# Optimization experiments

Hardware: AMD Instinct MI355X
Metric: run time of the kernel (lower is better)

The kernel has to match this reference:

```python
import math
import jax, jax.numpy as jnp
from jax import lax

D_MODEL = 1024
BATCH = 16
SEQ = 2048
DEPTH = 2
DEC_BATCH = 8
DEC_SEQ = 2048

HY_WIDTH = D_MODEL // 2
HY_ORDER = 2
FILT_EMB = 33
FILT_BANDS = (FILT_EMB - 1) // 2
FILT_HIDDEN = 64
DECAY_TARGET = 1e-2
FAST_DECAY_PCT = 0.3
SLOW_DECAY_PCT = 1.5
N_DIR = 2
HEAD_DIM = 64
N_Q_HEADS = (D_MODEL // 2) // HEAD_DIM
N_KV_HEADS = 2
GQA_GROUP = N_Q_HEADS // N_KV_HEADS
WINDOW = 128
BLOCK = 128
ROPE_THETA = 10000.0
ATTN_WIDTH = N_Q_HEADS * HEAD_DIM
KV_WIDTH = N_KV_HEADS * HEAD_DIM
HY_COLS = (HY_ORDER + 1) * HY_WIDTH
IN_COLS = HY_COLS + ATTN_WIDTH + 2 * KV_WIDTH + 2 * D_MODEL
SPLITS = (HY_COLS, HY_COLS + ATTN_WIDTH, HY_COLS + ATTN_WIDTH + KV_WIDTH,
          HY_COLS + ATTN_WIDTH + 2 * KV_WIDTH, HY_COLS + ATTN_WIDTH + 2 * KV_WIDTH + D_MODEL)
PEER_HEADS = 8
N_KEYS = 128
N_EXPERTS = N_KEYS * N_KEYS
PEER_TOPK = 16
PEER_QDIM = 256
PEER_HALF = PEER_QDIM // 2
PEER_CHUNK = 128
EPS = 1e-6


def rmsnorm(x, gain):
    x32 = x.astype(jnp.float32)
    y = x32 * lax.rsqrt(jnp.mean(x32 * x32, axis=-1, keepdims=True) + EPS)
    return y.astype(x.dtype) * gain


def rope(x):
    L = x.shape[1]
    inv = ROPE_THETA ** (-jnp.arange(0, HEAD_DIM, 2, dtype=jnp.float32) / HEAD_DIM)
    ang = jnp.arange(L, dtype=jnp.float32)[:, None] * inv[None, :]
    cos = jnp.cos(ang)[None, :, None, :]
    sin = jnp.sin(ang)[None, :, None, :]
    x32 = x.astype(jnp.float32)
    x1, x2 = x32[..., :HEAD_DIM // 2], x32[..., HEAD_DIM // 2:]
    return jnp.concatenate([x1 * cos - x2 * sin, x2 * cos + x1 * sin], axis=-1).astype(x.dtype)


def implicit_filters(L, w1, b1, freq, w2, b2, w3):
    f32 = jnp.float32
    t = jnp.linspace(0.0, 1.0, L, dtype=f32)[:, None]
    w = 2.0 * math.pi * jnp.arange(L, dtype=f32)[:, None] / L
    bands = jnp.linspace(1e-4, FILT_BANDS - 1, FILT_BANDS, dtype=f32)[None, :]
    z = jnp.concatenate([t, jnp.cos(bands * w), -jnp.sin(bands * w)], axis=-1)
    fr = freq.astype(f32)
    a = jnp.sin(fr * (z @ w1.astype(f32) + b1.astype(f32)))
    a = jnp.sin(fr * (a @ w2.astype(f32) + b2.astype(f32)))
    hf = (a @ w3.astype(f32)).reshape(L, HY_ORDER, N_DIR, HY_WIDTH)
    max_decay = math.log(DECAY_TARGET) / FAST_DECAY_PCT
    min_decay = math.log(DECAY_TARGET) / SLOW_DECAY_PCT
    deltas = jnp.linspace(min_decay, max_decay, HY_WIDTH, dtype=f32)
    hf = hf * jnp.exp(-t * jnp.abs(deltas))[:, None, None, :]
    h_full = jnp.concatenate([hf[:, :, 0], jnp.zeros((1, HY_ORDER, HY_WIDTH), f32), hf[:0:-1, :, 1]], axis=0)
    return jnp.fft.rfft(h_full, axis=0)


def fftconv(u, Hf, bias):
    L = u.shape[1]
    u32 = u.astype(jnp.float32)
    U = jnp.fft.rfft(u32, n=2 * L, axis=1)
    y = jnp.fft.irfft(U * Hf[None], n=2 * L, axis=1)[:, :L]
    return (y + u32 * bias.astype(jnp.float32)).astype(u.dtype)


def window_attention(q, k, v, sink):
    B, L = q.shape[0], q.shape[1]
    nb = L // BLOCK
    qb = q.reshape(B, nb, BLOCK, N_KV_HEADS, GQA_GROUP, HEAD_DIM)
    pad = ((0, 0), (BLOCK, BLOCK), (0, 0), (0, 0))
    kp = jnp.pad(k, pad).reshape(B, nb + 2, BLOCK, N_KV_HEADS, HEAD_DIM)
    vp = jnp.pad(v, pad).reshape(B, nb + 2, BLOCK, N_KV_HEADS, HEAD_DIM)
    kb = jnp.concatenate([kp[:, :-2], kp[:, 1:-1], kp[:, 2:]], axis=2)
    vb = jnp.concatenate([vp[:, :-2], vp[:, 1:-1], vp[:, 2:]], axis=2)
    s = jnp.einsum('bnqkgd,bnjkd->bnkgqj', qb, kb).astype(jnp.float32) * (HEAD_DIM ** -0.5)
    blk = jnp.arange(nb)[:, None, None] * BLOCK
    qpos = blk + jnp.arange(BLOCK)[None, :, None]
    kpos = blk - BLOCK + jnp.arange(3 * BLOCK)[None, None, :]
    valid = (jnp.abs(kpos - qpos) <= WINDOW) & (kpos >= 0) & (kpos < L)
    s = jnp.where(valid[None, :, None, None], s, -jnp.inf)
    sk = sink.astype(jnp.float32).reshape(N_KV_HEADS, GQA_GROUP)[None, None, :, :, None, None]
    m = jnp.maximum(jnp.max(s, axis=-1, keepdims=True), sk)
    p = jnp.exp(s - m)
    p = p / (jnp.sum(p, axis=-1, keepdims=True) + jnp.exp(sk - m))
    o = jnp.einsum('bnkgqj,bnjkd->bnqkgd', p.astype(v.dtype), vb)
    return o.reshape(B, L, ATTN_WIDTH)


def token_mixer(h, w_in, conv_w, conv_b, f_w1, f_b1, f_freq, f_w2, f_b2, f_w3, f_bias,
                q_gain, k_gain, sink, w_pa, w_pb, w_out):
    B, L, _ = h.shape
    z = h @ w_in
    hy, q, k, v, ga, gb = jnp.split(z, SPLITS, axis=-1)
    hp = jnp.pad(hy, ((0, 0), (1, 1), (0, 0)))
    hy = hp[:, :-2] * conv_w[0] + hp[:, 1:-1] * conv_w[1] + hp[:, 2:] * conv_w[2] + conv_b
    v0, x1, x2 = jnp.split(hy, HY_ORDER + 1, axis=-1)
    Hf = implicit_filters(L, f_w1, f_b1, f_freq, f_w2, f_b2, f_w3)
    zz = x1 * fftconv(v0, Hf[:, 0], f_bias[0])
    ya = x2 * fftconv(zz, Hf[:, 1], f_bias[1])
    q = rope(rmsnorm(q.reshape(B, L, N_Q_HEADS, HEAD_DIM), q_gain))
    k = rope(rmsnorm(k.reshape(B, L, N_KV_HEADS, HEAD_DIM), k_gain))
    v = v.reshape(B, L, N_KV_HEADS, HEAD_DIM)
    yb = window_attention(q, k, v, sink)
    merged = jax.nn.sigmoid(ga) * (ya @ w_pa) + jax.nn.sigmoid(gb) * (yb @ w_pb)
    return merged @ w_out


def peer(h, wq, k1, k2, u_tab, v_tab):
    B, L, D = h.shape
    T = B * L
    ht = h.reshape(T, D)
    q = (ht @ wq).reshape(T, PEER_HEADS, PEER_QDIM)
    s1 = jnp.einsum('thd,nd->thn', q[..., :PEER_HALF], k1).astype(jnp.float32)
    s2 = jnp.einsum('thd,nd->thn', q[..., PEER_HALF:], k2).astype(jnp.float32)
    v1, i1 = lax.top_k(s1, PEER_TOPK)
    v2, i2 = lax.top_k(s2, PEER_TOPK)
    cand = (v1[..., :, None] + v2[..., None, :]).reshape(T, PEER_HEADS, PEER_TOPK * PEER_TOPK)
    vs, ic = lax.top_k(cand, PEER_TOPK)
    e1 = jnp.take_along_axis(i1, ic // PEER_TOPK, axis=-1)
    e2 = jnp.take_along_axis(i2, ic % PEER_TOPK, axis=-1)
    idx = e1 * N_KEYS + e2
    g = jax.nn.softmax(vs, axis=-1).astype(h.dtype)
    nc = T // PEER_CHUNK

    def chunk(args):
        xc, ec, gc = args
        a = jnp.einsum('td,thkd->thk', xc, u_tab[ec])
        w = gc * jax.nn.gelu(a, approximate=False)
        return jnp.einsum('thk,thkd->td', w, v_tab[ec])

    y = lax.map(chunk, (ht.reshape(nc, PEER_CHUNK, D),
                        idx.reshape(nc, PEER_CHUNK, PEER_HEADS, PEER_TOPK),
                        g.reshape(nc, PEER_CHUNK, PEER_HEADS, PEER_TOPK)))
    return y.reshape(B, L, D)


def trunk(x, c, w_mod, b_mod, g_norm1, g_norm2, w_in, conv_w, conv_b, f_w1, f_b1, f_freq, f_w2, f_b2, f_w3,
          f_bias, q_gain, k_gain, sink, w_pa, w_pb, w_out, peer_wq, peer_k1, peer_k2, peer_u, peer_v):
    for l in range(DEPTH):
        mod = jax.nn.silu(c) @ w_mod[l] + b_mod[l]
        sh1, sc1, gt1, sh2, sc2, gt2 = [m[:, None, :] for m in jnp.split(mod, 6, axis=-1)]
        h = rmsnorm(x, g_norm1[l]) * (1.0 + sc1) + sh1
        x = x + gt1 * token_mixer(h, w_in[l], conv_w[l], conv_b[l], f_w1[l], f_b1[l], f_freq[l], f_w2[l],
                                  f_b2[l], f_w3[l], f_bias[l], q_gain[l], k_gain[l], sink[l],
                                  w_pa[l], w_pb[l], w_out[l])
        h = rmsnorm(x, g_norm2[l]) * (1.0 + sc2) + sh2
        x = x + gt2 * peer(h, peer_wq[l], peer_k1[l], peer_k2[l], peer_u[l], peer_v[l])
    return x


def setup_inputs(seed: int = 0) -> dict:
    key = jax.random.key(seed)
    ks = iter(jax.random.split(key, 32))
    f32 = jnp.float32

    def nrm(shape, scale):
        return jax.random.normal(next(ks), shape, f32) * scale

    def gain(shape):
        return 1.0 + nrm(shape, 0.02)

    D = D_MODEL
    return {
        'x_prompt': nrm((BATCH, SEQ, D), 1.0),
        'x_sample': nrm((DEC_BATCH, DEC_SEQ, D), 1.0),
        'c_prompt': nrm((BATCH, D), 1.0),
        'c_sample': nrm((DEC_BATCH, D), 1.0),
        'w_mod': nrm((DEPTH, D, 6 * D), 0.5 * D ** -0.5),
        'b_mod': nrm((DEPTH, 6 * D), 0.02),
        'g_norm1': gain((DEPTH, D)),
        'g_norm2': gain((DEPTH, D)),
        'w_in': nrm((DEPTH, D, IN_COLS), D ** -0.5),
        'conv_w': nrm((DEPTH, 3, HY_COLS), 3 ** -0.5),
        'conv_b': nrm((DEPTH, HY_COLS), 0.02),
        'f_w1': nrm((DEPTH, FILT_EMB, FILT_HIDDEN), FILT_EMB ** -0.5),
        'f_b1': nrm((DEPTH, FILT_HIDDEN), 0.02),
        'f_freq': gain((DEPTH, FILT_HIDDEN)),
        'f_w2': nrm((DEPTH, FILT_HIDDEN, FILT_HIDDEN), FILT_HIDDEN ** -0.5),
        'f_b2': nrm((DEPTH, FILT_HIDDEN), 0.02),
        'f_w3': nrm((DEPTH, FILT_HIDDEN, HY_ORDER * N_DIR * HY_WIDTH), 0.02),
        'f_bias': nrm((DEPTH, HY_ORDER, HY_WIDTH), 0.5),
        'q_gain': gain((DEPTH, HEAD_DIM)),
        'k_gain': gain((DEPTH, HEAD_DIM)),
        'sink': nrm((DEPTH, N_Q_HEADS), 0.5),
        'w_pa': nrm((DEPTH, HY_WIDTH, D), HY_WIDTH ** -0.5),
        'w_pb': nrm((DEPTH, ATTN_WIDTH, D), ATTN_WIDTH ** -0.5),
        'w_out': nrm((DEPTH, D, D), D ** -0.5),
        'peer_wq': nrm((DEPTH, D, PEER_HEADS * PEER_QDIM), D ** -0.5),
        'peer_k1': nrm((DEPTH, N_KEYS, PEER_HALF), PEER_HALF ** -0.5),
        'peer_k2': nrm((DEPTH, N_KEYS, PEER_HALF), PEER_HALF ** -0.5),
        'peer_u': nrm((DEPTH, N_EXPERTS, D), D ** -0.5),
        'peer_v': nrm((DEPTH, N_EXPERTS, D), PEER_HEADS ** -0.5),
    }


def reference(x_prompt, x_sample, c_prompt, c_sample, w_mod, b_mod, g_norm1, g_norm2, w_in, conv_w, conv_b,
              f_w1, f_b1, f_freq, f_w2, f_b2, f_w3, f_bias, q_gain, k_gain, sink, w_pa, w_pb, w_out,
              peer_wq, peer_k1, peer_k2, peer_u, peer_v):
    y_prompt = trunk(x_prompt, c_prompt, w_mod, b_mod, g_norm1, g_norm2, w_in, conv_w, conv_b, f_w1, f_b1,
                     f_freq, f_w2, f_b2, f_w3, f_bias, q_gain, k_gain, sink, w_pa, w_pb, w_out,
                     peer_wq, peer_k1, peer_k2, peer_u, peer_v)
    y_sample = trunk(x_sample, c_sample, w_mod, b_mod, g_norm1, g_norm2, w_in, conv_w, conv_b, f_w1, f_b1,
                     f_freq, f_w2, f_b2, f_w3, f_bias, q_gain, k_gain, sink, w_pa, w_pb, w_out,
                     peer_wq, peer_k1, peer_k2, peer_u, peer_v)
    return (y_prompt, y_sample)
```

## Files before the change

### kernel.hip

```cpp
#include <hip/hip_runtime.h>
#include <hip/hip_bf16.h>
#include <hip/hip_cooperative_groups.h>
#include <cstdio>
#include <cstdint>
namespace cg = cooperative_groups;

typedef unsigned short bf16_t;
using bf16x8 = __attribute__((ext_vector_type(8))) short;
using f32x16 = __attribute__((ext_vector_type(16))) float;

constexpr int DM = 1024;
constexpr int NB = 24;
constexpr int SEQ = 2048;
constexpr int NTOK = NB * SEQ;
constexpr int NBP = 16;
constexpr int INC = 4352;
constexpr int HYC = 1536;
constexpr int HYW = 512;
constexpr int QKVC = 768;
constexpr int TM = 192;
constexpr int NTILE = NTOK / TM;
constexpr int NTHR = 512;
constexpr int NEXP = 16384;
constexpr int SMEM_BYTES = 155648;
#ifndef REP_DE
#define REP_DE 1
#endif
#ifndef REP_C
#define REP_C 1
#endif
#ifndef REP_G
#define REP_G 1
#endif
#ifndef REP_I1
#define REP_I1 1
#endif
#ifndef REP_P0
#define REP_P0 1
#endif

struct Params {
  const float *x_prompt, *x_sample, *c_prompt, *c_sample, *w_mod, *b_mod, *g1, *g2, *w_in, *conv_w, *conv_b;
  const float *f_w1, *f_b1, *f_freq, *f_w2, *f_b2, *f_w3, *f_bias, *q_gain, *k_gain, *sink, *w_pa, *w_pb, *w_out;
  const float *peer_wq, *peer_k1, *peer_k2, *peer_u, *peer_v;
  float* out;
  bf16_t *WinT, *WpaT, *WpbT, *WoutT, *WcT, *Gf, *zT, *zqkv, *yaT, *yb, *hbuf, *merged, *yatok;
  unsigned char *tabU8, *tabV8;
  unsigned short* pidx;
  bf16_t* wbuf;
  float *pg, *pgu, *mod, *rope, *sclU, *sclV, *apart;
  unsigned* wq;
};

__device__ __forceinline__ float bf2f(bf16_t v) { return __uint_as_float(((unsigned)v) << 16); }
__device__ __forceinline__ bf16_t f2bf(float f) {
  unsigned u = __float_as_uint(f);
  u += 0x7FFFu + ((u >> 16) & 1u);
// ... 243 lines not shown
  float* wqs = (float*)smem;
  float* ks = wqs + 64 * 129;
  const int tid = otid();
  const float* wq = p.peer_wq + (size_t)l * DM * 2048;
  const float* kk = ((ph & 1) ? p.peer_k2 : p.peer_k1) + (size_t)l * 128 * 128;
  __syncthreads();
  for (int e = tid; e < 64 * 128; e += NTHR) {
    int r = e >> 7, d = e & 127;
    wqs[r * 129 + d] = wq[(size_t)(kt * 64 + r) * 2048 + ph * 128 + d];
  }
  for (int e = tid; e < 128 * 128; e += NTHR) {
    int r = e >> 7, d = e & 127;
    ks[r * 129 + d] = kk[r * 128 + d];
  }
  __syncthreads();
  const int key = tid & 127, k0 = (tid >> 7) * 16;
  float acc[16];
#pragma unroll
  for (int i = 0; i < 16; ++i) acc[i] = 0.f;
  for (int d = 0; d < 128; ++d) {
    float kv = ks[key * 129 + d];
#pragma unroll
    for (int i = 0; i < 16; ++i) acc[i] += wqs[(k0 + i) * 129 + d] * kv;
  }
  bf16_t* dst = p.WcT + ((size_t)l * 2048 + ph * 128 + key) * DM + kt * 64 + k0;
  uint4 o0, o1;
  o0.x = pack2(acc[0], acc[1]); o0.y = pack2(acc[2], acc[3]); o0.z = pack2(acc[4], acc[5]); o0.w = pack2(acc[6], acc[7]);
  o1.x = pack2(acc[8], acc[9]); o1.y = pack2(acc[10], acc[11]); o1.z = pack2(acc[12], acc[13]); o1.w = pack2(acc[14], acc[15]);
  *(uint4*)dst = o0; *(uint4*)(dst + 8) = o1;
}

__device__ void p0_mod_item(const Params& p, int l, int cc, char* smem) {
  float* sc = (float*)smem;
  const int tid = otid();
  __syncthreads();
  for (int e = tid; e < NB * DM; e += NTHR) {
    int b = e >> 10, k = e & 1023;
    float v = crow(p, b)[k];
    sc[k * 24 + b] = v / (1.f + __expf(-v));
  }
  __syncthreads();
  const int n = cc * 512 + tid;
  float acc[24];
#pragma unroll
  for (int b = 0; b < 24; ++b) acc[b] = 0.f;
  const float* wm = p.w_mod + (size_t)l * DM * 6144 + n;
  for (int k0 = 0; k0 < DM; k0 += 8) {
    float wv[8];
#pragma unroll
    for (int j = 0; j < 8; ++j) wv[j] = wm[(size_t)(k0 + j) * 6144];
#pragma unroll
    for (int j = 0; j < 8; ++j) {
      const float4* s4 = (const float4*)(sc + (k0 + j) * 24);
#pragma unroll
      for (int q = 0; q < 6; ++q) {
        float4 s = s4[q];
        acc[q * 4 + 0] += s.x * wv[j]; acc[q * 4 + 1] += s.y * wv[j]; acc[q * 4 + 2] += s.z * wv[j]; acc[q * 4 + 3] += s.w * wv[j];
      }
    }
  }
  const float bm = p.b_mod[l * 6144 + n];
#pragma unroll
  for (int b = 0; b < 24; ++b) p.mod[((size_t)l * NB + b) * 6144 + n] = acc[b] + bm;
}

__device__ void p0_filter_item(const Params& p, int l, int tc, char* smem) {
  float* feat = (float*)smem;
  float* a1 = feat + 32 * 33;
  float* a2 = a1 + 32 * 64;
  bf16_t* stage = (bf16_t*)(a2 + 32 * 64);
  const int tid = otid();
  const int t0 = tc * 32;
  __syncthreads();
  for (int e = tid; e < 32 * 33; e += NTHR) {
    int pp = e / 33, f = e % 33;
    int ti = t0 + pp;
    float v;
    if (f == 0) v = (float)ti / (float)(SEQ - 1);
    else {
      int bi = (f - 1) & 15;
      float band = 1e-4f + (float)bi * ((15.f - 1e-4f) / 15.f);
      float wv = 2.0f * 3.14159265358979323846f * (float)ti / (float)SEQ;
      float arg = band * wv;
      v = (f <= 16) ? cosf(arg) : -sinf(arg);
    }
    feat[pp * 33 + f] = v;
  }
  __syncthreads();
  const float* w1 = p.f_w1 + l * 33 * 64; const float* b1 = p.f_b1 + l * 64; const float* fq = p.f_freq + l * 64;
  const float* w2 = p.f_w2 + l * 64 * 64; const float* b2 = p.f_b2 + l * 64;
  for (int e = tid; e < 32 * 64; e += NTHR) {
    int pp = e >> 6, j = e & 63;
    float s = b1[j];
    for (int f = 0; f < 33; ++f) s += feat[pp * 33 + f] * w1[f * 64 + j];
    a1[pp * 64 + j] = sinf(fq[j] * s);
  }
// ... 18 lines not shown
      float s = 0.f;
#pragma unroll
      for (int i = 0; i < 64; ++i) s += a2[pp * 64 + i] * wr[i];
      float tt = (float)(t0 + pp) / (float)(SEQ - 1);
      s *= __expf(-tt * delta);
      if (t0 + pp == 0 && ((n >> 9) & 1) == 0) s += p.f_bias[(l * 2 + (n >> 10)) * 512 + c];
      stage[n * 32 + pp] = f2bf(s);
    }
  }
  __syncthreads();
  for (int e = tid; e < 2048 * 32; e += NTHR) {
    int n = e >> 5, pp = e & 31;
    int o = n >> 10, d = (n >> 9) & 1, c = n & 511;
    int t = t0 + pp;
    bf16_t* g = p.Gf + ((size_t)((l * 2 + o) * 512 + c)) * 4096;
    if (d == 0) g[2048 - t] = stage[n * 32 + pp];
    else if (t >= 1) g[2048 + t] = stage[n * 32 + pp];
    if (t == 0 && d == 0) g[0] = 0;
  }
}

__device__ void p0_rope_item(const Params& p, int it) {
  int e = it * 512 + otid();
  int pos = e >> 5, i = e & 31;
  float inv = powf(10000.f, -(float)(2 * i) / 64.f);
  float ang = (float)pos * inv;
  p.rope[e * 2 + 0] = cosf(ang);
  p.rope[e * 2 + 1] = sinf(ang);
}

constexpr int P0_TR_PER_LAYER = 16 * 68 + 8 * 16 + 8 * 16 + 16 * 16;
constexpr int P0_N_TR = 2 * P0_TR_PER_LAYER;
constexpr int P0_N_WC = 2 * 16 * 16;
constexpr int P0_N_MOD = 2 * 12;
constexpr int P0_N_FILT = 2 * 64;
constexpr int P0_N_ROPE = 128;
constexpr int P0_TOTAL = P0_N_MOD + P0_N_FILT + P0_N_WC + P0_N_ROPE + P0_N_TR;

__device__ void phase_p0(const Params& p, char* smem) {
  if (blockIdx.x == 0 && threadIdx.x < 32) p.wq[threadIdx.x] = 0u;
  if (blockIdx.x == 0 && threadIdx.x == 64) p.wq[64] = 0u;
  for (int it = blockIdx.x; it < P0_TOTAL; it += gridDim.x) {
    int i = it;
    if (i < P0_N_MOD) { p0_mod_item(p, i / 12, i % 12, smem); continue; }
    i -= P0_N_MOD;
    if (i < P0_N_FILT) { p0_filter_item(p, i / 64, i % 64, smem); continue; }
    i -= P0_N_FILT;
    if (i < P0_N_WC) { p0_wc_item(p, i >> 8, (i >> 4) & 15, i & 15, smem); continue; }
    i -= P0_N_WC;
    if (i < P0_N_ROPE) { p0_rope_item(p, i); continue; }
    i -= P0_N_ROPE;
    {
      int l = i / P0_TR_PER_LAYER, j = i % P0_TR_PER_LAYER;
      if (j < 16 * 68) { p0_transpose_tile(p.w_in + (size_t)l * DM * INC, p.WinT + (size_t)l * INC * DM, DM, INC, j / 68, j % 68, smem); continue; }
      j -= 16 * 68;
      if (j < 128) { p0_transpose_tile(p.w_pa + (size_t)l * HYW * DM, p.WpaT + (size_t)l * DM * HYW, HYW, DM, j / 16, j % 16, smem); continue; }
      j -= 128;
      if (j < 128) { p0_transpose_tile(p.w_pb + (size_t)l * HYW * DM, p.WpbT + (size_t)l * DM * HYW, HYW, DM, j / 16, j % 16, smem); continue; }
      j -= 128;
      p0_transpose_tile(p.w_out + (size_t)l * DM * DM, p.WoutT + (size_t)l * DM * DM, DM, DM, j / 16, j % 16, smem);
    }
  }
}

__device__ void norm_rows(const Params& p, int tile, int l, int which, bool from_inputs, char* smem) {
  float* scl = (float*)smem;
  float* shf = scl + 2048;
  const int tid = otid(), lane = tid & 63, w = tid >> 6;
  const int tok0 = tile * TM;
  const int b0 = tok0 >> 11;
  const float* g = (which ? p.g2 : p.g1) + l * DM;
  __syncthreads();
  for (int e = tid; e < 2048; e += NTHR) {
    int bi = e >> 10, j = e & 1023;
    int b = b0 + bi; if (b > NB - 1) b = NB - 1;
    const float* m = p.mod + ((size_t)l * NB + b) * 6144 + which * 3072;
    scl[e] = g[j] * (1.f + m[1024 + j]);
// ... 82 lines not shown
}
__device__ __forceinline__ void conv8_eval(const Conv8In& c, float w0, float w1, float w2, float cb, float (&o)[8]) {
  float z[10];
  z[0] = bf2f(c.l);
  z[1] = lo2f(c.v.x); z[2] = hi2f(c.v.x); z[3] = lo2f(c.v.y); z[4] = hi2f(c.v.y);
  z[5] = lo2f(c.v.z); z[6] = hi2f(c.v.z); z[7] = lo2f(c.v.w); z[8] = hi2f(c.v.w);
  z[9] = bf2f(c.r);
#pragma unroll
  for (int i = 0; i < 8; ++i) o[i] = z[i] * w0 + z[i + 1] * w1 + z[i + 2] * w2 + cb;
}

typedef short s16x4 __attribute__((ext_vector_type(4)));
__device__ __forceinline__ s16x4 tr_read4(const bf16_t* lds_ptr) {
  return __builtin_amdgcn_ds_read_tr16_b64_v4i16((__attribute__((address_space(3))) s16x4*)(lds_ptr));
}

constexpr int HY_GS_ELEMS = 4112;
constexpr int HY_US_ROWS = 2072;
__device__ __forceinline__ void hyena_load_g(const Params& p, int l, int o, int c, bf16_t* Gs, int tid) {
  const bf16_t* g = p.Gf + ((size_t)((l * 2 + o) * 512 + c)) * 4096;
  *(uint4*)(Gs + 8 + tid * 8) = *(const uint4*)(g + tid * 8);
  if (tid == 0) { unsigned z = 0; asm volatile("" : "+v"(z)); const uint4 z4 = make_uint4(z, z, z, z); *(uint4*)Gs = z4; *(uint4*)(Gs + 4104) = z4; }
}

__device__ __forceinline__ void hyena_kloop(const bf16_t* Gs, const bf16_t* us, int rho, int lane, f32x16 (&acc)[8]) {
#pragma unroll
  for (int a = 0; a < 8; ++a)
#pragma unroll
    for (int j = 0; j < 16; ++j) acc[a][j] = 0.f;
  const int i = lane & 31, hh = lane >> 5;
  const bf16_t* ga = Gs + (2040 - 8 * i + 8 * hh) - 1792;
  const int l16 = lane & 15, q = l16 >> 2, pq = l16 & 3, g4 = lane >> 4;
  const bf16_t* ub = us + (rho + 8 * (g4 >> 1) + q) * 24 + 16 * (g4 & 1) + 4 * pq;
  bf16x8 af[2][8], bf[2];
  auto load_frags = [&](int kap, int buf) {
    const s16x4 b0 = tr_read4(ub + kap * 384);
    const s16x4 b1 = tr_read4(ub + kap * 384 + 96);
    bf[buf][0] = b0[0]; bf[buf][1] = b0[1]; bf[buf][2] = b0[2]; bf[buf][3] = b0[3];
    bf[buf][4] = b1[0]; bf[buf][5] = b1[1]; bf[buf][6] = b1[2]; bf[buf][7] = b1[3];
#pragma unroll
    for (int a = 0; a < 8; ++a) af[buf][a] = *(const bf16x8*)(ga + kap * 16 + 256 * (7 - a));
  };
  load_frags(0, 0);
#pragma unroll 1
  for (int kap = 0; kap < 128; kap += 2) {
    load_frags(kap + 1, 1);
    __builtin_amdgcn_sched_barrier(0);
#pragma unroll
    for (int a = 0; a < 8; ++a) acc[a] = __builtin_amdgcn_mfma_f32_32x32x16_bf16(af[0][a], bf[0], acc[a], 0, 0, 0);
    __builtin_amdgcn_sched_barrier(0);
    load_frags(kap + 2, 0);
    __builtin_amdgcn_sched_barrier(0);
#pragma unroll
    for (int a = 0; a < 8; ++a) acc[a] = __builtin_amdgcn_mfma_f32_32x32x16_bf16(af[1][a], bf[1], acc[a], 0, 0, 0);
    __builtin_amdgcn_sched_barrier(0);
  }
#pragma unroll
  for (int a = 0; a < 8; ++a) acc[a] = __builtin_amdgcn_mfma_f32_32x32x16_bf16(af[0][a], bf[0], acc[a], 0, 0, 0);
}

__device__ __forceinline__ void hyena_acc_to_us(const f32x16 (&acc)[8], bf16_t* us, int rho, int lane) {
  const int n = lane & 31, hh = lane >> 5;
  if (n < 24) {
#pragma unroll
    for (int a = 0; a < 8; ++a)
#pragma unroll
      for (int r = 0; r < 16; ++r) {
        const int t = 256 * a + rho + 8 * ((r & 3) + 8 * (r >> 2) + 4 * hh);
        us[(t + 16) * 24 + n] = f2bf(acc[a][r]);
      }
  }
}

__device__ void hyena_item(const Params& p, int l, int c, char* smem) {
  bf16_t* Gs = (bf16_t*)smem;
  bf16_t* us = (bf16_t*)(smem + 8256);
  const int tid = otid();
  const int lane = tid & 63, w = tid >> 6;
  const float* cw = p.conv_w + (size_t)l * 3 * HYC;
  const float* cbp = p.conv_b + (size_t)l * HYC;
  __syncthreads();
  hyena_load_g(p, l, 0, c, Gs, tid);
  {
    unsigned z = 0; asm volatile("" : "+v"(z)); const uint4 z4 = make_uint4(z, z, z, z);
    if (tid < 48) *(uint4*)(us + tid * 8) = z4;
    else if (tid < 48 + 26) *(uint4*)(us + 2064 * 24 + (tid - 48) * 8) = z4;
  }
  {
    const float w0 = cw[c], w1 = cw[HYC + c], w2 = cw[2 * HYC + c], cb = cbp[c];
#pragma unroll 1
    for (int q0 = tid; q0 < 24 * 256; q0 += 4 * NTHR) {
// ... 371 lines not shown
          if ((i & k) == 0) { v[i] = hi; v[l] = lo; } else { v[i] = lo; v[l] = hi; }
        }
      }
}
__device__ __forceinline__ void merge16_desc(float (&top)[16], const float (&g)[16]) {
#pragma unroll
  for (int i = 0; i < 16; ++i) top[i] = fmaxf(top[i], g[15 - i]);
#pragma unroll
  for (int j = 8; j >= 1; j >>= 1)
#pragma unroll
    for (int i = 0; i < 16; ++i) {
      const int l = i ^ j;
      if (l > i) { const float hi = fmaxf(top[i], top[l]), lo = fminf(top[i], top[l]); top[i] = hi; top[l] = lo; }
    }
}
__device__ __forceinline__ void topk_insert(float (&key)[16], float kx) {
#pragma unroll
  for (int i = 0; i < 16; ++i) {
    const float hi = fmaxf(key[i], kx);
    kx = fminf(key[i], kx);
    key[i] = hi;
  }
}

__device__ void phase_g(const Params& p, int tile, int l, char* smem) {
  norm_rows(p, tile, l, 1, false, smem);
  const int tid = otid();
  const int tok0 = tile * TM;
  const bf16_t* Ah = p.hbuf + (size_t)tok0 * DM;
  const bf16_t* Wc = p.WcT + (size_t)l * 2048 * DM;
  float* sc = (float*)smem;
  f32x16 acc[3][2];
  float v1k[16], v2k[16];
#pragma unroll 1
  for (int ch = 0; ch < 16; ++ch) {
    if ((ch & 1) == 0) gemm_core2<2>(Ah, DM, Wc + (size_t)(ch * 128) * DM, DM, DM, smem, acc);
    acc_to_lds<2>(acc, sc, 129, ch & 1);
    __syncthreads();
    if (tid < TM) {
      float key[16];
      const float* row = sc + tid * 129;
#pragma unroll
      for (int i = 0; i < 16; ++i) key[i] = __uint_as_float((__float_as_uint(row[i]) & 0xFFFFFF80u) | (unsigned)i);
      sort16_desc(key);
#pragma unroll 1
      for (int j0 = 16; j0 < 128; j0 += 16) {
        float g[16];
#pragma unroll
        for (int i = 0; i < 16; ++i) g[i] = __uint_as_float((__float_as_uint(row[j0 + i]) & 0xFFFFFF80u) | (unsigned)(j0 + i));
        sort16_desc(g);
        merge16_desc(key, g);
      }
      if ((ch & 1) == 0) {
#pragma unroll
        for (int i = 0; i < 16; ++i) v1k[i] = key[i];
      } else {
#pragma unroll
        for (int i = 0; i < 16; ++i) v2k[i] = key[i];
        float top[16];
#pragma unroll
        for (int i = 0; i < 16; ++i) top[i] = -INFINITY;
#pragma unroll
        for (int i = 0; i < 16; ++i)
#pragma unroll
          for (int j = 0; j < 16; ++j)
            if ((i + 1) * (j + 1) <= 16) {
// ... 7 lines not shown
        for (int k = 0; k < 16; ++k) { ex[k] = __expf(top[k] - mx); sum += ex[k]; }
        const float inv = 1.f / sum;
        const int hh = ch >> 1;
        const size_t ob = ((size_t)(tok0 + tid) * 8 + hh) * 16;
#pragma unroll
        for (int k = 0; k < 16; ++k) {
          const unsigned code = __float_as_uint(top[k]) & 0xFFu;
          const unsigned ii = code >> 4, jj = code & 15u;
          unsigned e1 = 0, e2 = 0;
#pragma unroll
          for (int q = 0; q < 16; ++q) {
            e1 = (ii == (unsigned)q) ? (__float_as_uint(v1k[q]) & 0x7Fu) : e1;
            e2 = (jj == (unsigned)q) ? (__float_as_uint(v2k[q]) & 0x7Fu) : e2;
          }
          const unsigned ee = e1 * 128 + e2;
          p.pidx[ob + k] = (unsigned short)ee;
          p.pg[ob + k] = ex[k] * inv * p.sclV[ee];
          p.pgu[ob + k] = p.sclU[ee];
        }
      }
    }
    __syncthreads();
  }
}

__device__ __forceinline__ unsigned xcc_id() { return (unsigned)__builtin_amdgcn_s_getreg((3 << 11) | 20) & 7u; }
__device__ __forceinline__ bool next_slice_item(unsigned* cnt, int& x, int& j, int& tries, char* smem, int tid) {
  int* sh = (int*)(smem + 8192);
  while (tries < 8) {
    __syncthreads();
    if (tid == 0) *sh = (int)atomicAdd(cnt + x, 1u);
    __syncthreads();
    j = *sh;
    if (j < 32) return true;
    x = (x + 1) & 7; ++tries;
  }
  return false;
}
__device__ __forceinline__ float dpp_xor1(float v) { return __builtin_bit_cast(float, __builtin_amdgcn_update_dpp(0, __builtin_bit_cast(int, v), 0xB1, 0xF, 0xF, true)); }
__device__ __forceinline__ float dpp_xor2(float v) { return __builtin_bit_cast(float, __builtin_amdgcn_update_dpp(0, __builtin_bit_cast(int, v), 0x4E, 0xF, 0xF, true)); }
__device__ __forceinline__ float dpp_hmirror(float v) { return __builtin_bit_cast(float, __builtin_amdgcn_update_dpp(0, __builtin_bit_cast(int, v), 0x141, 0xF, 0xF, true)); }
__device__ __forceinline__ float dpp_ror8(float v) { return __builtin_bit_cast(float, __builtin_amdgcn_update_dpp(0, __builtin_bit_cast(int, v), 0x128, 0xF, 0xF, true)); }

struct I1Ctx { uint4 h0, h1, e0, e1; };
__device__ __forceinline__ void i1_load_ctx(const Params& p, int tok, int x, int g, int ch, I1Ctx& c) {
  const bf16_t* hr = p.hbuf + (size_t)tok * DM + x * 128 + ch * 16;
  c.h0 = *(const uint4*)hr; c.h1 = *(const uint4*)(hr + 8);
  const uint4* pi = (const uint4*)(p.pidx + (size_t)tok * 128 + g * 16);
  c.e0 = pi[0]; c.e1 = pi[1];
}
__device__ __forceinline__ void peer_issue_rows(const unsigned char* Tx, const uint4& e0, const uint4& e1, uint4 (&rows)[16]) {
  const unsigned ew[8] = {e0.x, e0.y, e0.z, e0.w, e1.x, e1.y, e1.z, e1.w};
#pragma unroll
  for (int rd = 0; rd < 16; ++rd) {
    const unsigned e = (ew[rd >> 1] >> (16 * (rd & 1))) & 0x3FFFu;
    rows[rd] = *(const uint4*)(Tx + (size_t)e * 128);
  }
}
__device__ __forceinline__ void i1_compute(const I1Ctx& c, const uint4 (&rows)[16], float* dst, int ch) {
  f32x2 hs[8];
  hs[0][0] = lo2f(c.h0.x); hs[0][1] = hi2f(c.h0.x); hs[1][0] = lo2f(c.h0.y); hs[1][1] = hi2f(c.h0.y);
  hs[2][0] = lo2f(c.h0.z); hs[2][1] = hi2f(c.h0.z); hs[3][0] = lo2f(c.h0.w); hs[3][1] = hi2f(c.h0.w);
  hs[4][0] = lo2f(c.h1.x); hs[4][1] = hi2f(c.h1.x); hs[5][0] = lo2f(c.h1.y); hs[5][1] = hi2f(c.h1.y);
  hs[6][0] = lo2f(c.h1.z); hs[6][1] = hi2f(c.h1.z); hs[7][0] = lo2f(c.h1.w); hs[7][1] = hi2f(c.h1.w);
  float res[16];
#pragma unroll
  for (int rd = 0; rd < 16; ++rd) {
    const unsigned wd[4] = {rows[rd].x, rows[rd].y, rows[rd].z, rows[rd].w};
    f32x2 acc2 = {0.f, 0.f};
#pragma unroll
    for (int q = 0; q < 4; ++q) {
      acc2 += __builtin_amdgcn_cvt_pk_f32_fp8((int)wd[q], false) * hs[2 * q];
      acc2 += __builtin_amdgcn_cvt_pk_f32_fp8((int)wd[q], true) * hs[2 * q + 1];
    }
    float d = acc2[0] + acc2[1];
    d += dpp_xor1(d); d += dpp_xor2(d); d += dpp_hmirror(d);
    res[rd] = d;
  }
  if (ch == 0) {
    float4* o = (float4*)dst;
    o[0] = make_float4(res[0], res[1], res[2], res[3]); o[1] = make_float4(res[4], res[5], res[6], res[7]);
    o[2] = make_float4(res[8], res[9], res[10], res[11]); o[3] = make_float4(res[12], res[13], res[14], res[15]);
  }
}

__device__ void phase_i1(const Params& p, int pass, char* smem) {
  const int tid = otid();
  const int lane = tid & 63, w = tid >> 6;
  const int g = lane >> 3, ch = lane & 7;
  int x = (int)xcc_id(), j = 0, tries = 0;
  while (next_slice_item(p.wq + pass * 8, x, j, tries, smem, tid)) {
    const unsigned char* Ux = p.tabU8 + (size_t)x * NEXP * 128 + ch * 16;
    float* ap = p.apart + (size_t)x * NTOK * 128 + g * 16;
    const int tokb = j * 1536 + w;
    I1Ctx c0, c1, c2;
    uint4 rowsA[16], rowsB[16];
    i1_load_ctx(p, tokb, x, g, ch, c0);
    i1_load_ctx(p, tokb + 8, x, g, ch, c1);
    i1_load_ctx(p, tokb + 16, x, g, ch, c2);
    peer_issue_rows(Ux, c0.e0, c0.e1, rowsA);
#pragma unroll 1
    for (int i = 0; i < 192; i += 2) {
      I1Ctx c3, c4;
      peer_issue_rows(Ux, c1.e0, c1.e1, rowsB);
      i1_load_ctx(p, tokb + 8 * min(i + 3, 191), x, g, ch, c3);
      i1_compute(c0, rowsA, ap + (size_t)(tokb + 8 * i) * 128, ch);
      peer_issue_rows(Ux, c2.e0, c2.e1, rowsA);
      i1_load_ctx(p, tokb + 8 * min(i + 4, 191), x, g, ch, c4);
      i1_compute(c1, rowsB, ap + (size_t)(tokb + 8 * (i + 1)) * 128, ch);
      c0 = c2; c1 = c3; c2 = c4;
    }
  }
}

__device__ void phase_w(const Params& p) {
  const int tid = otid();
  const size_t npair8 = (size_t)NTOK * 128 / 8;
  for (size_t q8 = (size_t)blockIdx.x * NTHR + tid; q8 < npair8; q8 += (size_t)gridDim.x * NTHR) {
    const size_t q = q8 * 8;
    float a[8];
#pragma unroll
    for (int i = 0; i < 8; ++i) a[i] = 0.f;
#pragma unroll
    for (int xx = 0; xx < 8; ++xx) {
      const float4 v0 = *(const float4*)(p.apart + (size_t)xx * NTOK * 128 + q);
      const float4 v1 = *(const float4*)(p.apart + (size_t)xx * NTOK * 128 + q + 4);
      a[0] += v0.x; a[1] += v0.y; a[2] += v0.z; a[3] += v0.w; a[4] += v1.x; a[5] += v1.y; a[6] += v1.z; a[7] += v1.w;
    }
    const float4 u0 = *(const float4*)(p.pgu + q), u1 = *(const float4*)(p.pgu + q + 4);
    const float4 g0 = *(const float4*)(p.pg + q), g1 = *(const float4*)(p.pg + q + 4);
    const float su[8] = {u0.x, u0.y, u0.z, u0.w, u1.x, u1.y, u1.z, u1.w};
    const float sg[8] = {g0.x, g0.y, g0.z, g0.w, g1.x, g1.y, g1.z, g1.w};
    float wv[8];
#pragma unroll
    for (int i = 0; i < 8; ++i) {
      const float av = a[i] * su[i];
      wv[i] = sg[i] * 0.5f * av * (1.f + erff(av * 0.70710678118654752f));
    }
    uint4 o; o.x = pack2(wv[0], wv[1]); o.y = pack2(wv[2], wv[3]); o.z = pack2(wv[4], wv[5]); o.w = pack2(wv[6], wv[7]);
    *(uint4*)(p.wbuf + q) = o;
  }
}

struct I2Ctx { uint4 e0, e1, w0, w1; };
__device__ __forceinline__ void i2_load_ctx(const Params& p, int tok, int g, I2Ctx& c) {
  const uint4* pi = (const uint4*)(p.pidx + (size_t)tok * 128 + g * 16);
  c.e0 = pi[0]; c.e1 = pi[1];
  const uint4* pw = (const uint4*)(p.wbuf + (size_t)tok * 128 + g * 16);
  c.w0 = pw[0]; c.w1 = pw[1];
}
__device__ __forceinline__ void i2_compute(const Params& p, const I2Ctx& c, const uint4 (&rows)[16], int tok, int l,
                                           int x, int g, int ch) {
  const unsigned ww[8] = {c.w0.x, c.w0.y, c.w0.z, c.w0.w, c.w1.x, c.w1.y, c.w1.z, c.w1.w};
  f32x2 acc[8];
#pragma unroll
  for (int i = 0; i < 8; ++i) acc[i] = f32x2{0.f, 0.f};
#pragma unroll
  for (int rd = 0; rd < 16; ++rd) {
    const unsigned wd[4] = {rows[rd].x, rows[rd].y, rows[rd].z, rows[rd].w};
    const float wsc = (rd & 1) ? hi2f(ww[rd >> 1]) : lo2f(ww[rd >> 1]);
    const f32x2 sw = {wsc, wsc};
#pragma unroll
    for (int q = 0; q < 4; ++q) {
      acc[2 * q] += sw * __builtin_amdgcn_cvt_pk_f32_fp8((int)wd[q], false);
      acc[2 * q + 1] += sw * __builtin_amdgcn_cvt_pk_f32_fp8((int)wd[q], true);
    }
  }
  float r[16];
#pragma unroll
  for (int i = 0; i < 8; ++i) { r[2 * i] = acc[i][0]; r[2 * i + 1] = acc[i][1]; }
#pragma unroll
  for (int i = 0; i < 16; ++i) {
    r[i] += dpp_ror8(r[i]); r[i] += __shfl_xor(r[i], 16, 64); r[i] += __shfl_xor(r[i], 32, 64);
  }
  if (g == 0) {
    const int b = tok >> 11;
    const int col = x * 128 + ch * 16;
    const float* gt = p.mod + ((size_t)l * NB + b) * 6144 + 5 * 1024 + col;
    float* xo = p.out + (size_t)tok * DM + col;
#pragma unroll
    for (int q = 0; q < 4; ++q) {
      float4 xv = *(const float4*)(xo + 4 * q);
      const float4 gv = *(const float4*)(gt + 4 * q);
      xv.x += gv.x * r[4 * q]; xv.y += gv.y * r[4 * q + 1]; xv.z += gv.z * r[4 * q + 2]; xv.w += gv.w * r[4 * q + 3];
      *(float4*)(xo + 4 * q) = xv;
    }
  }
}

__device__ void phase_i2(const Params& p, int l, int pass, char* smem) {
  const int tid = otid();
  const int lane = tid & 63, w = tid >> 6;
  const int g = lane >> 3, ch = lane & 7;
  int x = (int)xcc_id(), j = 0, tries = 0;
  while (next_slice_item(p.wq + pass * 8, x, j, tries, smem, tid)) {
    const unsigned char* Vx = p.tabV8 + (size_t)x * NEXP * 128 + ch * 16;
    const int tokb = j * 1536 + w;
    I2Ctx c0, c1, c2;
    uint4 rowsA[16], rowsB[16];
    i2_load_ctx(p, tokb, g, c0);
    i2_load_ctx(p, tokb + 8, g, c1);
    i2_load_ctx(p, tokb + 16, g, c2);
    peer_issue_rows(Vx, c0.e0, c0.e1, rowsA);
#pragma unroll 1
    for (int i = 0; i < 192; i += 2) {
      I2Ctx c3, c4;
      peer_issue_rows(Vx, c1.e0, c1.e1, rowsB);
      i2_load_ctx(p, tokb + 8 * min(i + 3, 191), g, c3);
      i2_compute(p, c0, rowsA, tokb + 8 * i, l, x, g, ch);
      peer_issue_rows(Vx, c2.e0, c2.e1, rowsA);
      i2_load_ctx(p, tokb + 8 * min(i + 4, 191), g, c4);
      i2_compute(p, c1, rowsB, tokb + 8 * (i + 1), l, x, g, ch);
      c0 = c2; c1 = c3; c2 = c4;
    }
  }
}

__device__ __forceinline__ void grid_bar(unsigned* cnt, unsigned& epoch) {
  ++epoch;
  const unsigned target = epoch * gridDim.x;
  __syncthreads();
  if (threadIdx.x == 0) {
    __builtin_amdgcn_fence(__ATOMIC_RELEASE, "agent");
    asm volatile("s_waitcnt vmcnt(0)" ::: "memory");
    __hip_atomic_fetch_add(cnt, 1u, __ATOMIC_RELAXED, __HIP_MEMORY_SCOPE_AGENT);
    while (__hip_atomic_load(cnt, __ATOMIC_RELAXED, __HIP_MEMORY_SCOPE_AGENT) < target) __builtin_amdgcn_s_sleep(1);
    __builtin_amdgcn_fence(__ATOMIC_ACQUIRE, "agent");
    asm volatile("s_waitcnt vmcnt(0)" ::: "memory");
  }
  __syncthreads();
}

__global__ void __launch_bounds__(NTHR) mega_kernel(Params p) {
  extern __shared__ __attribute__((aligned(16))) char smem[];
  cg::grid_group grid = cg::this_grid();
  unsigned epoch = 0;
  for (int rep = 0; rep < REP_P0; ++rep) phase_p0(p, smem);
  grid.sync();
  for (int l = 0; l < 2; ++l) {
    for (int rep = 0; rep < REP_C; ++rep)
    for (int tile = blockIdx.x; tile < NTILE; tile += gridDim.x) phase_c(p, tile, l, l == 0, smem);
    grid_bar(p.wq + 64, epoch);
    for (int rep = 0; rep < REP_DE; ++rep) phase_de(p, l, smem);
    grid_bar(p.wq + 64, epoch);
    for (int tile = blockIdx.x; tile < NTILE; tile += gridDim.x) {
      phase_f(p, tile, l, l == 0, smem);
// ... 68 lines not shown
```

Baseline: 6.844 ms.

## Split mod GEMM over k-groups, shrink PEER slices, reduce-scatter i2, fp16 dot in i1

Splits the adaLN modulation GEMM into many more work items, each reducing over eight k-groups in shared memory, so more blocks share phase 0. Shrinks the PEER work-queue slice from 1536 to 384 tokens for better load balance. Replaces the i2 all-reduce with a butterfly reduce-scatter so every lane writes two output columns, and prefetches residual and gate values. Moves the i1 dot product to fp8-to-fp16 conversion with fdot2 and drops the double-buffered fragment prefetch in the Hyena MFMA loop. The fp16 accumulation risks precision, and more queue items add atomic traffic.

```diff
diff --git a/kernel.hip b/kernel.hip
--- a/kernel.hip
+++ b/kernel.hip
@@ -23,6 +23,9 @@
 constexpr int NTHR = 512;
 constexpr int NEXP = 16384;
 constexpr int SMEM_BYTES = 155648;
+constexpr int I_TOK = 384;
+constexpr int I_NJ = NTOK / I_TOK;
+constexpr int I_TW = I_TOK / 8;
 #ifndef REP_DE
 #define REP_DE 1
 #endif
@@ -332,6 +335,7 @@
 
 __device__ void p0_mod_item(const Params& p, int l, int cc, char* smem) {
   float* sc = (float*)smem;
+  float* red = sc + 1024 * 24;
   const int tid = otid();
   __syncthreads();
   for (int e = tid; e < NB * DM; e += NTHR) {
@@ -340,12 +344,14 @@
     sc[k * 24 + b] = v / (1.f + __expf(-v));
   }
   __syncthreads();
-  const int n = cc * 512 + tid;
+  const int col = tid & 63, kg = tid >> 6;
+  const int n = cc * 64 + col;
   float acc[24];
 #pragma unroll
   for (int b = 0; b < 24; ++b) acc[b] = 0.f;
   const float* wm = p.w_mod + (size_t)l * DM * 6144 + n;
-  for (int k0 = 0; k0 < DM; k0 += 8) {
+#pragma unroll 1
+  for (int k0 = kg * 128; k0 < kg * 128 + 128; k0 += 8) {
     float wv[8];
 #pragma unroll
     for (int j = 0; j < 8; ++j) wv[j] = wm[(size_t)(k0 + j) * 6144];
@@ -354,14 +360,21 @@
       const float4* s4 = (const float4*)(sc + (k0 + j) * 24);
 #pragma unroll
       for (int q = 0; q < 6; ++q) {
-        float4 s = s4[q];
-        acc[q * 4 + 0] += s.x * wv[j]; acc[q * 4 + 1] += s.y * wv[j]; acc[q * 4 + 2] += s.z * wv[j]; acc[q * 4 + 3] += s.w * wv[j];
-      }
-    }
-  }
-  const float bm = p.b_mod[l * 6144 + n];
-#pragma unroll
-  for (int b = 0; b < 24; ++b) p.mod[((size_t)l * NB + b) * 6144 + n] = acc[b] + bm;
+        float4 sv = s4[q];
+        acc[q * 4 + 0] += sv.x * wv[j]; acc[q * 4 + 1] += sv.y * wv[j]; acc[q * 4 + 2] += sv.z * wv[j]; acc[q * 4 + 3] += sv.w * wv[j];
+      }
+    }
+  }
+#pragma unroll
+  for (int b = 0; b < 24; ++b) red[(kg * 24 + b) * 64 + col] = acc[b];
+  __syncthreads();
+  for (int e = tid; e < 24 * 64; e += NTHR) {
+    const int b = e >> 6, c2 = e & 63;
+    float sum = p.b_mod[l * 6144 + cc * 64 + c2];
+#pragma unroll
+    for (int g = 0; g < 8; ++g) sum += red[(g * 24 + b) * 64 + c2];
+    p.mod[((size_t)l * NB + b) * 6144 + cc * 64 + c2] = sum;
+  }
 }
 
 __device__ void p0_filter_item(const Params& p, int l, int tc, char* smem) {
@@ -446,7 +459,7 @@
 constexpr int P0_TR_PER_LAYER = 16 * 68 + 8 * 16 + 8 * 16 + 16 * 16;
 constexpr int P0_N_TR = 2 * P0_TR_PER_LAYER;
 constexpr int P0_N_WC = 2 * 16 * 16;
-constexpr int P0_N_MOD = 2 * 12;
+constexpr int P0_N_MOD = 2 * 96;
 constexpr int P0_N_FILT = 2 * 64;
 constexpr int P0_N_ROPE = 128;
 constexpr int P0_TOTAL = P0_N_MOD + P0_N_FILT + P0_N_WC + P0_N_ROPE + P0_N_TR;
@@ -456,7 +469,7 @@
   if (blockIdx.x == 0 && threadIdx.x == 64) p.wq[64] = 0u;
   for (int it = blockIdx.x; it < P0_TOTAL; it += gridDim.x) {
     int i = it;
-    if (i < P0_N_MOD) { p0_mod_item(p, i / 12, i % 12, smem); continue; }
+    if (i < P0_N_MOD) { p0_mod_item(p, i / 96, i % 96, smem); continue; }
     i -= P0_N_MOD;
     if (i < P0_N_FILT) { p0_filter_item(p, i / 64, i % 64, smem); continue; }
     i -= P0_N_FILT;
@@ -605,31 +618,19 @@
   const bf16_t* ga = Gs + (2040 - 8 * i + 8 * hh) - 1792;
   const int l16 = lane & 15, q = l16 >> 2, pq = l16 & 3, g4 = lane >> 4;
   const bf16_t* ub = us + (rho + 8 * (g4 >> 1) + q) * 24 + 16 * (g4 & 1) + 4 * pq;
-  bf16x8 af[2][8], bf[2];
-  auto load_frags = [&](int kap, int buf) {
+#pragma unroll 1
+  for (int kap = 0; kap < 129; ++kap) {
     const s16x4 b0 = tr_read4(ub + kap * 384);
     const s16x4 b1 = tr_read4(ub + kap * 384 + 96);
-    bf[buf][0] = b0[0]; bf[buf][1] = b0[1]; bf[buf][2] = b0[2]; bf[buf][3] = b0[3];
-    bf[buf][4] = b1[0]; bf[buf][5] = b1[1]; bf[buf][6] = b1[2]; bf[buf][7] = b1[3];
-#pragma unroll
-    for (int a = 0; a < 8; ++a) af[buf][a] = *(const bf16x8*)(ga + kap * 16 + 256 * (7 - a));
-  };
-  load_frags(0, 0);
-#pragma unroll 1
-  for (int kap = 0; kap < 128; kap += 2) {
-    load_frags(kap + 1, 1);
-    __builtin_amdgcn_sched_barrier(0);
-#pragma unroll
-    for (int a = 0; a < 8; ++a) acc[a] = __builtin_amdgcn_mfma_f32_32x32x16_bf16(af[0][a], bf[0], acc[a], 0, 0, 0);
-    __builtin_amdgcn_sched_barrier(0);
-    load_frags(kap + 2, 0);
-    __builtin_amdgcn_sched_barrier(0);
-#pragma unroll
-    for (int a = 0; a < 8; ++a) acc[a] = __builtin_amdgcn_mfma_f32_32x32x16_bf16(af[1][a], bf[1], acc[a], 0, 0, 0);
-    __builtin_amdgcn_sched_barrier(0);
-  }
-#pragma unroll
-  for (int a = 0; a < 8; ++a) acc[a] = __builtin_amdgcn_mfma_f32_32x32x16_bf16(af[0][a], bf[0], acc[a], 0, 0, 0);
+    bf16x8 bfrag;
+    bfrag[0] = b0[0]; bfrag[1] = b0[1]; bfrag[2] = b0[2]; bfrag[3] = b0[3];
+    bfrag[4] = b1[0]; bfrag[5] = b1[1]; bfrag[6] = b1[2]; bfrag[7] = b1[3];
+#pragma unroll
+    for (int a = 0; a < 8; ++a) {
+      const bf16x8 af = *(const bf16x8*)(ga + kap * 16 + 256 * (7 - a));
+      acc[a] = __builtin_amdgcn_mfma_f32_32x32x16_bf16(af, bfrag, acc[a], 0, 0, 0);
+    }
+  }
 }
 
 __device__ __forceinline__ void hyena_acc_to_us(const f32x16 (&acc)[8], bf16_t* us, int rho, int lane) {
@@ -1067,6 +1068,8 @@
   float* sc = (float*)smem;
   f32x16 acc[3][2];
   float v1k[16], v2k[16];
+#pragma unroll
+  for (int i = 0; i < 16; ++i) { v1k[i] = 0.f; v2k[i] = 0.f; }
 #pragma unroll 1
   for (int ch = 0; ch < 16; ++ch) {
     if ((ch & 1) == 0) gemm_core2<2>(Ah, DM, Wc + (size_t)(ch * 128) * DM, DM, DM, smem, acc);
@@ -1140,7 +1143,7 @@
     if (tid == 0) *sh = (int)atomicAdd(cnt + x, 1u);
     __syncthreads();
     j = *sh;
-    if (j < 32) return true;
+    if (j < I_NJ) return true;
     x = (x + 1) & 7; ++tries;
   }
   return false;
@@ -1157,31 +1160,33 @@
   const uint4* pi = (const uint4*)(p.pidx + (size_t)tok * 128 + g * 16);
   c.e0 = pi[0]; c.e1 = pi[1];
 }
-__device__ __forceinline__ void peer_issue_rows(const unsigned char* Tx, const uint4& e0, const uint4& e1, uint4 (&rows)[16]) {
+__device__ __forceinline__ void peer_issue_rows(const unsigned char* Tslice, unsigned lane_off, const uint4& e0, const uint4& e1, uint4 (&rows)[16]) {
   const unsigned ew[8] = {e0.x, e0.y, e0.z, e0.w, e1.x, e1.y, e1.z, e1.w};
 #pragma unroll
   for (int rd = 0; rd < 16; ++rd) {
     const unsigned e = (ew[rd >> 1] >> (16 * (rd & 1))) & 0x3FFFu;
-    rows[rd] = *(const uint4*)(Tx + (size_t)e * 128);
-  }
+    rows[rd] = *(const uint4*)(Tslice + (e * 128u + lane_off));
+  }
+}
+typedef _Float16 f16x2 __attribute__((ext_vector_type(2)));
+__device__ __forceinline__ f16x2 bf2_to_h2(unsigned u) {
+  f16x2 r; r[0] = (_Float16)lo2f(u); r[1] = (_Float16)hi2f(u); return r;
 }
 __device__ __forceinline__ void i1_compute(const I1Ctx& c, const uint4 (&rows)[16], float* dst, int ch) {
-  f32x2 hs[8];
-  hs[0][0] = lo2f(c.h0.x); hs[0][1] = hi2f(c.h0.x); hs[1][0] = lo2f(c.h0.y); hs[1][1] = hi2f(c.h0.y);
-  hs[2][0] = lo2f(c.h0.z); hs[2][1] = hi2f(c.h0.z); hs[3][0] = lo2f(c.h0.w); hs[3][1] = hi2f(c.h0.w);
-  hs[4][0] = lo2f(c.h1.x); hs[4][1] = hi2f(c.h1.x); hs[5][0] = lo2f(c.h1.y); hs[5][1] = hi2f(c.h1.y);
-  hs[6][0] = lo2f(c.h1.z); hs[6][1] = hi2f(c.h1.z); hs[7][0] = lo2f(c.h1.w); hs[7][1] = hi2f(c.h1.w);
+  f16x2 hs[8];
+  hs[0] = bf2_to_h2(c.h0.x); hs[1] = bf2_to_h2(c.h0.y); hs[2] = bf2_to_h2(c.h0.z); hs[3] = bf2_to_h2(c.h0.w);
+  hs[4] = bf2_to_h2(c.h1.x); hs[5] = bf2_to_h2(c.h1.y); hs[6] = bf2_to_h2(c.h1.z); hs[7] = bf2_to_h2(c.h1.w);
   float res[16];
 #pragma unroll
   for (int rd = 0; rd < 16; ++rd) {
     const unsigned wd[4] = {rows[rd].x, rows[rd].y, rows[rd].z, rows[rd].w};
-    f32x2 acc2 = {0.f, 0.f};
+    float d0 = 0.f, d1 = 0.f;
 #pragma unroll
     for (int q = 0; q < 4; ++q) {
-      acc2 += __builtin_amdgcn_cvt_pk_f32_fp8((int)wd[q], false) * hs[2 * q];
-      acc2 += __builtin_amdgcn_cvt_pk_f32_fp8((int)wd[q], true) * hs[2 * q + 1];
-    }
-    float d = acc2[0] + acc2[1];
+      d0 = __builtin_amdgcn_fdot2(__builtin_amdgcn_cvt_scalef32_pk_f16_fp8((int)wd[q], 1.0f, false), hs[2 * q], d0, false);
+      d1 = __builtin_amdgcn_fdot2(__builtin_amdgcn_cvt_scalef32_pk_f16_fp8((int)wd[q], 1.0f, true), hs[2 * q + 1], d1, false);
+    }
+    float d = d0 + d1;
     d += dpp_xor1(d); d += dpp_xor2(d); d += dpp_hmirror(d);
     res[rd] = d;
   }
@@ -1198,23 +1203,24 @@
   const int g = lane >> 3, ch = lane & 7;
   int x = (int)xcc_id(), j = 0, tries = 0;
   while (next_slice_item(p.wq + pass * 8, x, j, tries, smem, tid)) {
-    const unsigned char* Ux = p.tabU8 + (size_t)x * NEXP * 128 + ch * 16;
+    const unsigned char* Ux = p.tabU8 + (size_t)x * NEXP * 128;
+    const unsigned loff = ch * 16;
     float* ap = p.apart + (size_t)x * NTOK * 128 + g * 16;
-    const int tokb = j * 1536 + w;
+    const int tokb = j * I_TOK + w;
     I1Ctx c0, c1, c2;
     uint4 rowsA[16], rowsB[16];
     i1_load_ctx(p, tokb, x, g, ch, c0);
     i1_load_ctx(p, tokb + 8, x, g, ch, c1);
     i1_load_ctx(p, tokb + 16, x, g, ch, c2);
-    peer_issue_rows(Ux, c0.e0, c0.e1, rowsA);
-#pragma unroll 1
-    for (int i = 0; i < 192; i += 2) {
+    peer_issue_rows(Ux, loff, c0.e0, c0.e1, rowsA);
+#pragma unroll 1
+    for (int i = 0; i < I_TW; i += 2) {
       I1Ctx c3, c4;
-      peer_issue_rows(Ux, c1.e0, c1.e1, rowsB);
-      i1_load_ctx(p, tokb + 8 * min(i + 3, 191), x, g, ch, c3);
+      peer_issue_rows(Ux, loff, c1.e0, c1.e1, rowsB);
+      i1_load_ctx(p, tokb + 8 * min(i + 3, I_TW - 1), x, g, ch, c3);
       i1_compute(c0, rowsA, ap + (size_t)(tokb + 8 * i) * 128, ch);
-      peer_issue_rows(Ux, c2.e0, c2.e1, rowsA);
-      i1_load_ctx(p, tokb + 8 * min(i + 4, 191), x, g, ch, c4);
+      peer_issue_rows(Ux, loff, c2.e0, c2.e1, rowsA);
+      i1_load_ctx(p, tokb + 8 * min(i + 4, I_TW - 1), x, g, ch, c4);
       i1_compute(c1, rowsB, ap + (size_t)(tokb + 8 * (i + 1)) * 128, ch);
       c0 = c2; c1 = c3; c2 = c4;
     }
@@ -1250,16 +1256,23 @@
   }
 }
 
-struct I2Ctx { uint4 e0, e1, w0, w1; };
-__device__ __forceinline__ void i2_load_ctx(const Params& p, int tok, int g, I2Ctx& c) {
-  const uint4* pi = (const uint4*)(p.pidx + (size_t)tok * 128 + g * 16);
+struct I2Ctx { uint4 e0, e1; };
+struct I2XG { uint4 w0, w1; float2 xv, gt; };
+__device__ __forceinline__ void i2_load_ctx(const Params& p, int tok, int l, int x, int g, int ch, I2Ctx& c) {
+  const unsigned off = (unsigned)tok * 256u + (unsigned)g * 32u;
+  const uint4* pi = (const uint4*)((const char*)p.pidx + off);
   c.e0 = pi[0]; c.e1 = pi[1];
-  const uint4* pw = (const uint4*)(p.wbuf + (size_t)tok * 128 + g * 16);
+}
+__device__ __forceinline__ void i2_load_xg(const Params& p, int tok, int l, int x, int g, int ch, I2XG& c) {
+  const unsigned off = (unsigned)tok * 256u + (unsigned)g * 32u;
+  const uint4* pw = (const uint4*)((const char*)p.wbuf + off);
   c.w0 = pw[0]; c.w1 = pw[1];
-}
-__device__ __forceinline__ void i2_compute(const Params& p, const I2Ctx& c, const uint4 (&rows)[16], int tok, int l,
-                                           int x, int g, int ch) {
-  const unsigned ww[8] = {c.w0.x, c.w0.y, c.w0.z, c.w0.w, c.w1.x, c.w1.y, c.w1.z, c.w1.w};
+  const unsigned col = (unsigned)(x * 128 + ch * 16 + 2 * g);
+  c.xv = *(const float2*)((const char*)p.out + ((unsigned)tok * 4096u + col * 4u));
+  c.gt = *(const float2*)((const char*)p.mod + ((unsigned)(l * NB + (tok >> 11)) * 24576u + 20480u + col * 4u));
+}
+__device__ __forceinline__ void i2_compute(const Params& p, const I2XG& xg, const uint4 (&rows)[16], int tok, int x, int g, int ch) {
+  const unsigned ww[8] = {xg.w0.x, xg.w0.y, xg.w0.z, xg.w0.w, xg.w1.x, xg.w1.y, xg.w1.z, xg.w1.w};
   f32x2 acc[8];
 #pragma unroll
   for (int i = 0; i < 8; ++i) acc[i] = f32x2{0.f, 0.f};
@@ -1277,23 +1290,32 @@
   float r[16];
 #pragma unroll
   for (int i = 0; i < 8; ++i) { r[2 * i] = acc[i][0]; r[2 * i + 1] = acc[i][1]; }
-#pragma unroll
-  for (int i = 0; i < 16; ++i) {
-    r[i] += dpp_ror8(r[i]); r[i] += __shfl_xor(r[i], 16, 64); r[i] += __shfl_xor(r[i], 32, 64);
-  }
-  if (g == 0) {
-    const int b = tok >> 11;
-    const int col = x * 128 + ch * 16;
-    const float* gt = p.mod + ((size_t)l * NB + b) * 6144 + 5 * 1024 + col;
-    float* xo = p.out + (size_t)tok * DM + col;
-#pragma unroll
-    for (int q = 0; q < 4; ++q) {
-      float4 xv = *(const float4*)(xo + 4 * q);
-      const float4 gv = *(const float4*)(gt + 4 * q);
-      xv.x += gv.x * r[4 * q]; xv.y += gv.y * r[4 * q + 1]; xv.z += gv.z * r[4 * q + 2]; xv.w += gv.w * r[4 * q + 3];
-      *(float4*)(xo + 4 * q) = xv;
-    }
-  }
+  const bool b2 = (g & 4) != 0, b1 = (g & 2) != 0, b0 = (g & 1) != 0;
+  float r8[8];
+#pragma unroll
+  for (int i = 0; i < 8; ++i) {
+    const float snd = b2 ? r[i] : r[i + 8];
+    const float kp = b2 ? r[i + 8] : r[i];
+    r8[i] = kp + __shfl_xor(snd, 32, 64);
+  }
+  float r4[4];
+#pragma unroll
+  for (int i = 0; i < 4; ++i) {
+    const float snd = b1 ? r8[i] : r8[i + 4];
+    const float kp = b1 ? r8[i + 4] : r8[i];
+    r4[i] = kp + __shfl_xor(snd, 16, 64);
+  }
+  float r2[2];
+#pragma unroll
+  for (int i = 0; i < 2; ++i) {
+    const float snd = b0 ? r4[i] : r4[i + 2];
+    const float kp = b0 ? r4[i + 2] : r4[i];
+    r2[i] = kp + dpp_ror8(snd);
+  }
+  float2 o;
+  o.x = xg.xv.x + xg.gt.x * r2[0];
+  o.y = xg.xv.y + xg.gt.y * r2[1];
+  *(float2*)((char*)p.out + ((unsigned)tok * 4096u + (unsigned)(x * 128 + ch * 16 + 2 * g) * 4u)) = o;
 }
 
 __device__ void phase_i2(const Params& p, int l, int pass, char* smem) {
@@ -1302,24 +1324,32 @@
   const int g = lane >> 3, ch = lane & 7;
   int x = (int)xcc_id(), j = 0, tries = 0;
   while (next_slice_item(p.wq + pass * 8, x, j, tries, smem, tid)) {
-    const unsigned char* Vx = p.tabV8 + (size_t)x * NEXP * 128 + ch * 16;
-    const int tokb = j * 1536 + w;
-    I2Ctx c0, c1, c2;
+    const unsigned char* Vx = p.tabV8 + (size_t)x * NEXP * 128;
+    const unsigned loff = ch * 16;
+    const int tokb = j * I_TOK + w;
+    I2Ctx c0, c1;
+    I2XG xa, xb;
     uint4 rowsA[16], rowsB[16];
-    i2_load_ctx(p, tokb, g, c0);
-    i2_load_ctx(p, tokb + 8, g, c1);
-    i2_load_ctx(p, tokb + 16, g, c2);
-    peer_issue_rows(Vx, c0.e0, c0.e1, rowsA);
-#pragma unroll 1
-    for (int i = 0; i < 192; i += 2) {
-      I2Ctx c3, c4;
-      peer_issue_rows(Vx, c1.e0, c1.e1, rowsB);
-      i2_load_ctx(p, tokb + 8 * min(i + 3, 191), g, c3);
-      i2_compute(p, c0, rowsA, tokb + 8 * i, l, x, g, ch);
-      peer_issue_rows(Vx, c2.e0, c2.e1, rowsA);
-      i2_load_ctx(p, tokb + 8 * min(i + 4, 191), g, c4);
-      i2_compute(p, c1, rowsB, tokb + 8 * (i + 1), l, x, g, ch);
-      c0 = c2; c1 = c3; c2 = c4;
+    i2_load_ctx(p, tokb, l, x, g, ch, c0);
+    i2_load_ctx(p, tokb + 8, l, x, g, ch, c1);
+    peer_issue_rows(Vx, loff, c0.e0, c0.e1, rowsA);
+    i2_load_xg(p, tokb, l, x, g, ch, xa);
+    i2_load_ctx(p, tokb + 8 * min(2, I_TW - 1), l, x, g, ch, c0);
+#pragma unroll 1
+    for (int i = 0; i < I_TW; i += 2) {
+      __builtin_amdgcn_sched_barrier(0);
+      peer_issue_rows(Vx, loff, c1.e0, c1.e1, rowsB);
+      i2_load_xg(p, tokb + 8 * (i + 1), l, x, g, ch, xb);
+      i2_load_ctx(p, tokb + 8 * min(i + 3, I_TW - 1), l, x, g, ch, c1);
+      __builtin_amdgcn_sched_barrier(0);
+      i2_compute(p, xa, rowsA, tokb + 8 * i, x, g, ch);
+      __builtin_amdgcn_sched_barrier(0);
+      peer_issue_rows(Vx, loff, c0.e0, c0.e1, rowsA);
+      i2_load_xg(p, tokb + 8 * min(i + 2, I_TW - 1), l, x, g, ch, xa);
+      i2_load_ctx(p, tokb + 8 * min(i + 4, I_TW - 1), l, x, g, ch, c0);
+      __builtin_amdgcn_sched_barrier(0);
+      i2_compute(p, xb, rowsB, tokb + 8 * (i + 1), x, g, ch);
+      __builtin_amdgcn_sched_barrier(0);
     }
   }
 }
```

New measurement: 6.527 ms. 4.6% less time.
